# Kernel optimization log

Hardware: AMD Instinct MI355X
Metric: run time of the kernel (lower is better)

The kernel has to match this reference:

```python
import math
import jax, jax.numpy as jnp
from jax import lax

D_MODEL = 1024
BATCH = 4
SEQ = 4096
DEPTH = 2

CHUNK = 64
EPS = 1e-6
D_MIX = D_MODEL
CONV_K = 4

SSD_HEADS = 8
SSD_HEAD_DIM = 64
SSD_DIM = SSD_HEADS * SSD_HEAD_DIM
SSD_GROUPS = 2
SSD_STATE = 128
SSD_CONV_DIM = SSD_DIM + 2 * SSD_GROUPS * SSD_STATE

ATT_HEADS = 4
ATT_KV_HEADS = 2
ATT_HEAD_DIM = 64
ATT_DIM = ATT_HEADS * ATT_HEAD_DIM
ATT_KV_DIM = ATT_KV_HEADS * ATT_HEAD_DIM
WINDOW = 128
WIN_CHUNKS = WINDOW // CHUNK

GDN_HEADS = 4
GDN_HEAD_K = 64
GDN_HEAD_V = 64
GDN_KDIM = GDN_HEADS * GDN_HEAD_K
GDN_DIM = GDN_HEADS * GDN_HEAD_V
GDN_CONV_DIM = 2 * GDN_KDIM + GDN_DIM

FF = ((8 * D_MODEL // 3 + 255) // 256) * 256

IN_SIZES = (ATT_DIM, ATT_KV_DIM, ATT_KV_DIM,
            SSD_DIM, SSD_CONV_DIM, SSD_HEADS,
            GDN_CONV_DIM, GDN_DIM, GDN_HEADS, GDN_HEADS)
IN_COLS = sum(IN_SIZES)


def _offsets(sizes):
    out, acc = [], 0
    for s in sizes[:-1]:
        acc += s
        out.append(acc)
    return out


def rmsnorm(x, w):
    xf = x.astype(jnp.float32)
    y = xf * lax.rsqrt(jnp.mean(xf * xf, axis=-1, keepdims=True) + EPS)
    return (y * w.astype(jnp.float32)).astype(x.dtype)


def l2norm(x):
    return x * lax.rsqrt(jnp.sum(x * x, axis=-1, keepdims=True) + EPS)


def causal_dwconv(x, w, b=None):
    k = w.shape[0]
    t = x.shape[1]
    xp = jnp.pad(x, ((0, 0), (k - 1, 0), (0, 0)))
    y = xp[:, 0:t] * w[0]
    for i in range(1, k):
        y = y + xp[:, i:i + t] * w[i]
    if b is not None:
        y = y + b
    return y


def alibi_slopes(n):
    return 2.0 ** (-8.0 * jnp.arange(1, n + 1, dtype=jnp.float32) / n)


def lower_exp_diff(cs):
    n = cs.shape[-1]
    tril = jnp.tril(jnp.ones((n, n), dtype=bool))
    diff = cs[..., :, None] - cs[..., None, :]
    return jnp.where(tril, jnp.exp(jnp.where(tril, diff, 0.0)), 0.0)


def swa_sink_alibi(q, k, v, sinks):
    bsz, t = q.shape[0], q.shape[1]
    nc = t // CHUNK
    grp = ATT_HEADS // ATT_KV_HEADS
    band = (WIN_CHUNKS + 1) * CHUNK
    qc = q.reshape(bsz, nc, CHUNK, ATT_KV_HEADS, grp, ATT_HEAD_DIM)
    padw = ((0, 0), (WIN_CHUNKS * CHUNK, 0), (0, 0))
    kp = jnp.pad(k, padw).reshape(bsz, nc + WIN_CHUNKS, CHUNK, ATT_KV_HEADS, ATT_HEAD_DIM)
    vp = jnp.pad(v, padw).reshape(bsz, nc + WIN_CHUNKS, CHUNK, ATT_KV_HEADS, ATT_HEAD_DIM)
    kb = jnp.concatenate([kp[:, j:j + nc] for j in range(WIN_CHUNKS + 1)], axis=2)
    vb = jnp.concatenate([vp[:, j:j + nc] for j in range(WIN_CHUNKS + 1)], axis=2)
    s = jnp.einsum('bcikgd,bcjkd->bckgij', qc, kb).astype(jnp.float32) * (ATT_HEAD_DIM ** -0.5)
    qi = jnp.arange(CHUNK)[:, None]
    kj = jnp.arange(band)[None, :]
    dist = jnp.abs(qi + WIN_CHUNKS * CHUNK - kj).astype(jnp.float32)
    slopes = alibi_slopes(ATT_HEADS).reshape(ATT_KV_HEADS, grp)
    s = s - slopes[:, :, None, None] * dist
    key_chunk = jnp.arange(nc)[:, None] - WIN_CHUNKS + (jnp.arange(band) // CHUNK)[None, :]
    valid = key_chunk >= 0
    s = jnp.where(valid[None, :, None, None, None, :], s, -jnp.inf)
    sink = jnp.broadcast_to(sinks.astype(jnp.float32).reshape(1, 1, ATT_KV_HEADS, grp, 1, 1),
                            s.shape[:-1] + (1,))
    p = jax.nn.softmax(jnp.concatenate([s, sink], axis=-1), axis=-1)[..., :band]
    o = jnp.einsum('bckgij,bcjkd->bcikgd', p.astype(v.dtype), vb)
    return o.reshape(bsz, t, ATT_DIM)


def ssd_mixer(z, xbc, dt, conv_w, conv_b, dt_bias, a_log, d_skip, norm_w):
    bsz, t = xbc.shape[0], xbc.shape[1]
    nc = t // CHUNK
    hpg = SSD_HEADS // SSD_GROUPS
    xbc = jax.nn.silu(causal_dwconv(xbc, conv_w, conv_b)).astype(jnp.float32)
    xs, bm, cm = jnp.split(xbc, [SSD_DIM, SSD_DIM + SSD_GROUPS * SSD_STATE], axis=-1)
    xs = xs.reshape(bsz, t, SSD_HEADS, SSD_HEAD_DIM)
    bm = jnp.repeat(bm.reshape(bsz, t, SSD_GROUPS, SSD_STATE), hpg, axis=2)
    cm = jnp.repeat(cm.reshape(bsz, t, SSD_GROUPS, SSD_STATE), hpg, axis=2)
    dt = jax.nn.softplus(dt.astype(jnp.float32) + dt_bias.astype(jnp.float32))
    a = -jnp.exp(a_log.astype(jnp.float32))
    xc = (xs * dt[..., None]).reshape(bsz, nc, CHUNK, SSD_HEADS, SSD_HEAD_DIM)
    bc = bm.reshape(bsz, nc, CHUNK, SSD_HEADS, SSD_STATE)
    cc = cm.reshape(bsz, nc, CHUNK, SSD_HEADS, SSD_STATE)
    da = (dt * a).reshape(bsz, nc, CHUNK, SSD_HEADS).transpose(0, 3, 1, 2)
    a_cs = jnp.cumsum(da, axis=-1)
    lmat = lower_exp_diff(a_cs)
    scores = jnp.einsum('bclhn,bcshn->bhcls', cc, bc) * lmat
    y_diag = jnp.einsum('bhcls,bcshp->bclhp', scores, xc)
    decay_states = jnp.exp(a_cs[..., -1:] - a_cs)
    chunk_states = jnp.einsum('bclhn,bhcl,bclhp->bchpn', bc, decay_states, xc)
    chunk_decay = jnp.exp(a_cs[..., -1])

    def step(state, inp):
        new, dec = inp
        return state * dec[..., None, None] + new, state

    init = jnp.zeros((bsz, SSD_HEADS, SSD_HEAD_DIM, SSD_STATE), jnp.float32)
    _, prev = lax.scan(step, init, (chunk_states.transpose(1, 0, 2, 3, 4),
                                    chunk_decay.transpose(2, 0, 1)))
    prev = prev.transpose(1, 0, 2, 3, 4)
    y_off = jnp.einsum('bclhn,bchpn,bhcl->bclhp', cc, prev, jnp.exp(a_cs))
    y = (y_diag + y_off).reshape(bsz, t, SSD_HEADS, SSD_HEAD_DIM) + xs * d_skip.astype(jnp.float32)[:, None]
    g = y.reshape(bsz, t, SSD_DIM) * jax.nn.silu(z.astype(jnp.float32))
    g = g.reshape(bsz, t, SSD_GROUPS, SSD_DIM // SSD_GROUPS)
    g = g * lax.rsqrt(jnp.mean(g * g, axis=-1, keepdims=True) + EPS)
    return (g.reshape(bsz, t, SSD_DIM) * norm_w.astype(jnp.float32)).astype(z.dtype)


def gdn_mixer(qkv, z, b, a, conv_w, dt_bias, a_log, norm_w):
    bsz, t = qkv.shape[0], qkv.shape[1]
    nc = t // CHUNK
    qkv = jax.nn.silu(causal_dwconv(qkv, conv_w)).astype(jnp.float32)
    q, k, v = jnp.split(qkv, [GDN_KDIM, 2 * GDN_KDIM], axis=-1)
    q = l2norm(q.reshape(bsz, t, GDN_HEADS, GDN_HEAD_K)) * (GDN_HEAD_K ** -0.5)
    k = l2norm(k.reshape(bsz, t, GDN_HEADS, GDN_HEAD_K))
    v = v.reshape(bsz, t, GDN_HEADS, GDN_HEAD_V)
    beta = jax.nn.sigmoid(b.astype(jnp.float32))
    g = -jnp.exp(a_log.astype(jnp.float32)) * jax.nn.softplus(a.astype(jnp.float32) + dt_bias.astype(jnp.float32))

    def chunks(u):
        return u.reshape(bsz, nc, CHUNK, GDN_HEADS, u.shape[-1]).transpose(0, 3, 1, 2, 4)

    qc, kc, vc = chunks(q), chunks(k), chunks(v)
    betac = beta.reshape(bsz, nc, CHUNK, GDN_HEADS).transpose(0, 3, 1, 2)
    gc = jnp.cumsum(g.reshape(bsz, nc, CHUNK, GDN_HEADS).transpose(0, 3, 1, 2), axis=-1)
    decay = lower_exp_diff(gc)
    kbeta = kc * betac[..., None]
    strict = jnp.tril(jnp.einsum('bhcid,bhcjd->bhcij', kbeta, kc) * decay, -1)
    rhs = jnp.concatenate([vc * betac[..., None], kbeta * jnp.exp(gc)[..., None]], axis=-1)
    sol = lax.linalg.triangular_solve(strict, rhs, left_side=True, lower=True, unit_diagonal=True)
    u, w = jnp.split(sol, [GDN_HEAD_V], axis=-1)
    qk = jnp.einsum('bhcid,bhcjd->bhcij', qc, kc) * decay

    def step(state, inp):
        q_i, k_i, u_i, w_i, qk_i, g_i = inp
        v_new = u_i - jnp.einsum('bhld,bhde->bhle', w_i, state)
        o = (jnp.einsum('bhld,bhde->bhle', q_i * jnp.exp(g_i)[..., None], state)
             + jnp.einsum('bhls,bhse->bhle', qk_i, v_new))
        g_last = g_i[..., -1]
        state = (state * jnp.exp(g_last)[..., None, None]
                 + jnp.einsum('bhld,bhle->bhde', k_i * jnp.exp(g_last[..., None] - g_i)[..., None], v_new))
        return state, o

    xs = tuple(jnp.moveaxis(u_, 2, 0) for u_ in (qc, kc, u, w, qk, gc))
    init = jnp.zeros((bsz, GDN_HEADS, GDN_HEAD_K, GDN_HEAD_V), jnp.float32)
    _, o = lax.scan(step, init, xs)
    o = o.transpose(1, 0, 3, 2, 4).reshape(bsz, t, GDN_HEADS, GDN_HEAD_V)
    o = o * lax.rsqrt(jnp.mean(o * o, axis=-1, keepdims=True) + EPS) * norm_w.astype(jnp.float32)
    o = o * jax.nn.silu(z.astype(jnp.float32).reshape(bsz, t, GDN_HEADS, GDN_HEAD_V))
    return o.reshape(bsz, t, GDN_DIM).astype(z.dtype)


def setup_inputs(seed: int = 0) -> dict:
    key = jax.random.key(seed)
    ks = jax.random.split(key, 24)
    L = DEPTH

    def nrm(k, shape, scale):
        return jax.random.normal(k, shape, jnp.float32) * scale

    def gain(k, shape):
        return 1.0 + 0.05 * jax.random.normal(k, shape, jnp.float32)

    def dt_bias_init(k, shape):
        u = jax.random.uniform(k, shape, jnp.float32, math.log(1e-3), math.log(1e-1))
        dtv = jnp.exp(u)
        return dtv + jnp.log(-jnp.expm1(-dtv))

    def a_log_init(k, shape):
        return jnp.log(jax.random.uniform(k, shape, jnp.float32, 1.0, 16.0))

    return {
        "x": nrm(ks[0], (BATCH, SEQ, D_MODEL), 1.0),
        "pre_mix_norm": gain(ks[1], (L, D_MODEL)),
        "post_mix_norm": gain(ks[2], (L, D_MODEL)),
        "pre_ffn_norm": gain(ks[3], (L, D_MODEL)),
        "post_ffn_norm": gain(ks[4], (L, D_MODEL)),
        "w_in": nrm(ks[5], (L, D_MODEL, IN_COLS), D_MODEL ** -0.5),
        "w_out": nrm(ks[6], (L, D_MIX, D_MODEL), D_MIX ** -0.5),
        "attn_sinks": nrm(ks[7], (L, ATT_HEADS), 0.5),
        "ssd_conv_w": nrm(ks[8], (L, CONV_K, SSD_CONV_DIM), CONV_K ** -0.5),
        "ssd_conv_b": nrm(ks[9], (L, SSD_CONV_DIM), 0.01),
        "ssd_dt_bias": dt_bias_init(ks[10], (L, SSD_HEADS)),
        "ssd_A_log": a_log_init(ks[11], (L, SSD_HEADS)),
        "ssd_D": 1.0 + 0.1 * jax.random.normal(ks[12], (L, SSD_HEADS), jnp.float32),
        "ssd_norm_w": gain(ks[13], (L, SSD_DIM)),
        "gdn_conv_w": nrm(ks[14], (L, CONV_K, GDN_CONV_DIM), CONV_K ** -0.5),
        "gdn_dt_bias": dt_bias_init(ks[15], (L, GDN_HEADS)),
        "gdn_A_log": a_log_init(ks[16], (L, GDN_HEADS)),
        "gdn_norm_w": gain(ks[17], (L, GDN_HEAD_V)),
        "ffn_w_gate": nrm(ks[18], (L, D_MODEL, FF), D_MODEL ** -0.5),
        "ffn_w_up": nrm(ks[19], (L, D_MODEL, FF), D_MODEL ** -0.5),
        "ffn_w_down": nrm(ks[20], (L, FF, D_MODEL), FF ** -0.5),
    }


def reference(x, pre_mix_norm, post_mix_norm, pre_ffn_norm, post_ffn_norm, w_in, w_out,
              attn_sinks, ssd_conv_w, ssd_conv_b, ssd_dt_bias, ssd_A_log, ssd_D, ssd_norm_w,
              gdn_conv_w, gdn_dt_bias, gdn_A_log, gdn_norm_w, ffn_w_gate, ffn_w_up, ffn_w_down):
    offs = _offsets(IN_SIZES)
# ... rest of the reference not shown
```

## Files before the change

kernel.hip:

```cpp
#include <hip/hip_runtime.h>
#include <hip/hip_cooperative_groups.h>
#include <cstdio>
#include <cstdint>
namespace cg = cooperative_groups;
namespace pg8 {
#define PG8_LAS __attribute__((address_space(3)))
typedef unsigned short bf16_t;
typedef short bf16x8 __attribute__((ext_vector_type(8)));
typedef float f32x4 __attribute__((ext_vector_type(4)));
typedef unsigned u32x4 __attribute__((ext_vector_type(4)));
constexpr int BM = 256, BK = 64, HALF = 128, HTB = HALF * BK * 2  , STAGE_BYTES = 8 * HTB, NXCD = 8, WGM = 8;

__host__ __device__ __forceinline__ int lds_byte(int r, int c) { const int st = (r >> 4) * 2 + (c >> 5), rr = r & 15, cc = c & 31, ob = rr * 64 + cc * 2; return st * 1024 + (ob ^ (((ob >> 9) & 1) << 5)); }
__host__ __device__ __forceinline__ void stage_rc(int b, int& R, int& C) { const int st = b / 1024, sb = b % 1024, swz = sb ^ (((sb >> 9) & 1) << 5); R = (st >> 1) * 16 + swz / 64; C = (st & 1) * 32 + (swz % 64) / 2; }
__host__ __device__ __forceinline__ int perm32(int rho) { const int n = rho >> 4, i = rho & 15; return 8 * (i >> 2) + 4 * n + (i & 3); }

struct Unit { int pm, pn; };
struct Gemm { const bf16_t* A; const bf16_t* Bt; int M, N, K; };

struct StaticOrder {
    int nM, nN, nwg, G, c;
    __host__ __device__ void init(int M, int N, int G_, int c_) { nM = M / BM; nN = N / BM; nwg = nM * nN; G = G_; c = c_; }
    __host__ __device__ bool next(int i, Unit& u) const {
        const long L = (long)i * G + c; if (L >= nwg) return false;
// ... 323 lines not shown
    f32x4 nv[4]; u32x2 nv16[4]; u32x2 ntw[4];
#pragma unroll
    for (int j = 0; j < 4; ++j) { if (RB) nv16[j] = *((const u32x2*)(res16 + (size_t)gw * DM) + lane + 64 * j); else nv[j] = *((const f32x4*)(res + (size_t)gw * DM) + lane + 64 * j);
        if (MODE != 0) ntw[j] = *((const u32x2*)(tmp + (size_t)gw * DM) + lane + 64 * j); }
    for (int m = gw; m < MTOK; m += NGW) {
        f32x4 v[4]; u32x2 ctw[4];
#pragma unroll
        for (int j = 0; j < 4; ++j) { if (RB) v[j] = (f32x4){bflo(nv16[j].x), bfhi(nv16[j].x), bflo(nv16[j].y), bfhi(nv16[j].y)}; else v[j] = nv[j]; if (MODE != 0) ctw[j] = ntw[j]; }
        { const int mn = (m + NGW < MTOK) ? m + NGW : m;
#pragma unroll
            for (int j = 0; j < 4; ++j) { if (RB) nv16[j] = *((const u32x2*)(res16 + (size_t)mn * DM) + lane + 64 * j); else nv[j] = *((const f32x4*)(res + (size_t)mn * DM) + lane + 64 * j);
                if (MODE != 0) ntw[j] = *((const u32x2*)(tmp + (size_t)mn * DM) + lane + 64 * j); } }
        if (MODE != 0) {
            f32x4 t[4]; float ss = 0.f;
#pragma unroll
            for (int j = 0; j < 4; ++j) { const u32x2 tw = ctw[j]; t[j] = (f32x4){bflo(tw.x), bfhi(tw.x), bflo(tw.y), bfhi(tw.y)}; ss += (t[j].x * t[j].x + t[j].y * t[j].y) + (t[j].z * t[j].z + t[j].w * t[j].w); }
            const float rstd = rsqrtf(wave_sum(ss) * (1.0f / DM) + EPS);
#pragma unroll
            for (int j = 0; j < 4; ++j) { v[j] = v[j] + t[j] * rstd * wp[j];
                if (OB) { u32x2 o; o.x = pk2(v[j].x, v[j].y); o.y = pk2(v[j].z, v[j].w); *((u32x2*)(xout16 + (size_t)m * DM) + lane + 64 * j) = o; }
                else *((f32x4*)(xout + (size_t)m * DM) + lane + 64 * j) = v[j]; }
        }
        if (MODE != 3) {
            float ss = 0.f;
#pragma unroll
            for (int j = 0; j < 4; ++j) ss += (v[j].x * v[j].x + v[j].y * v[j].y) + (v[j].z * v[j].z + v[j].w * v[j].w);
            const float rstd = rsqrtf(wave_sum(ss) * (1.0f / DM) + EPS);
#pragma unroll
            for (int j = 0; j < 4; ++j) { v[j] = v[j] * rstd * wn[j];
                u32x2 o; o.x = pk2(v[j].x, v[j].y); o.y = pk2(v[j].z, v[j].w); *((u32x2*)(XN + (size_t)m * DM) + lane + 64 * j) = o; }
            if (MODE == 0 || MODE == 2) {
                float mine = 0.f;
#pragma unroll
                for (int c = 0; c < 16; ++c) { float s = 0.f; asm volatile("" ::: "memory");
#pragma unroll
                    for (int j = 0; j < 4; ++j) { const f32x4 w = *((const LAS f32x4*)(wsT + c * DM) + lane + 64 * j); s += (v[j].x * w.x + v[j].y * w.y) + (v[j].z * w.z + v[j].w * w.w); }
                    s = red16_sum(s); mine = ((lane & 15) == c) ? s : mine; }
                mine += __shfl_xor(mine, 16); mine += __shfl_xor(mine, 32);
                if (lane < 16) SMALL[(size_t)m * 16 + lane] = mine;
            }
        }
    }
}

DEV void attn_unit(const Params& p, int l, int u, LAS unsigned char* lds, int tid) {
    asm volatile("" : "+v"(tid));
    const int b = u >> 7, c = (u >> 1) & 63, kvh = u & 1, wave = tid >> 6, lane = tid & 63;
    const bf16* PROJ = (const bf16*)(p.ws + WS_PROJ); bf16* MIX = (bf16*)(p.ws + WS_MIX);
    LAS bf16* Qs = (LAS bf16*)lds;
    LAS bf16* Ks = Qs + 128 * 72;
    LAS bf16* Vt = Ks + 192 * 72;
    LAS bf16* Ps = Vt + 64 * 200;
    const size_t t0 = (size_t)b * SEQ + (size_t)c * CH;
    {
        u32x4 rq[2], rk[3], rv[3];
#pragma unroll
        for (int k = 0; k < 2; ++k) { const int idx = tid + k * 512, r = idx >> 3, v = idx & 7, g = r >> 6, i = r & 63;
            rq[k] = *(const u32x4*)(PROJ + (t0 + i) * NPROJ + kvh * 128 + g * 64 + v * 8); }
#pragma unroll
        for (int k = 0; k < 3; ++k) { const int idx = tid + k * 512, j = idx >> 3, v = idx & 7; const bool valid = (c - 2 + (j >> 6)) >= 0;
            rk[k] = (u32x4){0u, 0u, 0u, 0u}; rv[k] = rk[k];
            if (valid) { const bf16* rowp = PROJ + (size_t)((long)t0 - 128 + j) * NPROJ; rk[k] = *(const u32x4*)(rowp + 256 + kvh * 64 + v * 8); rv[k] = *(const u32x4*)(rowp + 384 + kvh * 64 + v * 8); } }
#pragma unroll
        for (int k = 0; k < 2; ++k) { const int idx = tid + k * 512, r = idx >> 3, v = idx & 7; *(LAS u32x4*)(Qs + r * 72 + v * 8) = rq[k]; }
#pragma unroll
        for (int k = 0; k < 3; ++k) { const int idx = tid + k * 512, j = idx >> 3, v = idx & 7; const u32x4 vv = rv[k];
            *(LAS u32x4*)(Ks + j * 72 + v * 8) = rk[k];
            LAS bf16* vt = Vt + (v * 8) * 200 + j;
            vt[0 * 200] = (bf16)(vv.x & 0xffffu); vt[1 * 200] = (bf16)(vv.x >> 16); vt[2 * 200] = (bf16)(vv.y & 0xffffu); vt[3 * 200] = (bf16)(vv.y >> 16);
            vt[4 * 200] = (bf16)(vv.z & 0xffffu); vt[5 * 200] = (bf16)(vv.z >> 16); vt[6 * 200] = (bf16)(vv.w & 0xffffu); vt[7 * 200] = (bf16)(vv.w >> 16); }
    }
    __syncthreads();
    {
        const int g = wave >> 2, h = kvh * 2 + g;
        const float slope = exp2f(-2.0f * (float)(h + 1)), sink = p.sinks[l * 4 + h];
        f32x4 s[12];
#pragma unroll
        for (int nt = 0; nt < 12; ++nt) s[nt] = mma_tile(Qs + wave * 16 * 72, 72, Ks + nt * 16 * 72, 72, 64, lane, (f32x4){0.f, 0.f, 0.f, 0.f});
#pragma unroll
        for (int j = 0; j < 4; ++j) {
            const int r = wave * 16 + (lane >> 4) * 4 + j, i = r & 63;
            float mx = sink;
#pragma unroll
            for (int nt = 0; nt < 12; ++nt) { const int jj = nt * 16 + (lane & 15);
                float val = s[nt][j] * 0.125f - slope * fabsf((float)(i + 128 - jj));
                if (c - 2 + (nt >> 2) < 0) val = -INFINITY;
                s[nt][j] = val; mx = fmaxf(mx, val); }
            mx = red16_max(mx);
            float sum = 0.f;
#pragma unroll
            for (int nt = 0; nt < 12; ++nt) { const float e = __expf(s[nt][j] - mx); s[nt][j] = e; sum += e; }
            sum = red16_sum(sum);
            sum += __expf(sink - mx);
            const float inv = frcp(sum);
#pragma unroll
            for (int nt = 0; nt < 12; ++nt) Ps[r * 200 + nt * 16 + (lane & 15)] = (bf16)f2bf(s[nt][j] * inv);
        }
    }
    __syncthreads();
#pragma unroll
    for (int nt = 0; nt < 4; ++nt) {
        const f32x4 acc = mma_tile(Vt + nt * 16 * 200, 200, Ps + wave * 16 * 200, 200, 192, lane, (f32x4){0.f, 0.f, 0.f, 0.f});
        const int r = wave * 16 + (lane & 15), g = r >> 6, i = r & 63, d0 = nt * 16 + (lane >> 4) * 4;
        u32x2 o; o.x = pk2(acc[0], acc[1]); o.y = pk2(acc[2], acc[3]);
        *(u32x2*)(MIX + (t0 + i) * DM + (kvh * 2 + g) * 64 + d0) = o;
    }
    __syncthreads();
}

template <int NCOLS> struct RawTile {
    static constexpr int VPR = NCOLS / 8, NV = 67 * VPR, NIT = (NV + 511) / 512;
    u32x4 r[NIT];
    DEV void issue(const bf16* PROJ, size_t t0, int c, int col0, int tid) {
#pragma unroll
        for (int k = 0; k < NIT; ++k) { const int idx = tid + k * 512, row = idx / VPR, v = idx % VPR;
            r[k] = (u32x4){0u, 0u, 0u, 0u};
            if (idx < NV && (c > 0 || row >= 3)) r[k] = *(const u32x4*)(PROJ + (size_t)((long)t0 - 3 + row) * NPROJ + col0 + v * 8); }
    }
    DEV void commit(LAS bf16* Raw, int rawld, int dcol0, int tid) const {
#pragma unroll
        for (int k = 0; k < NIT; ++k) { const int idx = tid + k * 512, row = idx / VPR, v = idx % VPR;
            if (idx < NV) *(LAS u32x4*)(Raw + row * rawld + dcol0 + v * 8) = r[k]; }
    }
};
DEV void ssd_p1_unit(const Params& p, int l, int u, LAS unsigned char* lds, int tid) {
    asm volatile("" : "+v"(tid));
    const int b = u >> 7, c = (u >> 1) & 63, g = u & 1, wave = tid >> 6, lane = tid & 63;
    const bf16* PROJ = (const bf16*)(p.ws + WS_PROJ);
    const float* SMALL = (const float*)(p.ws + WS_SMALL);
    float* ACS = (float*)(p.ws + WS_ACS); float* CDEC = (float*)(p.ws + WS_CDEC);
    bf16* STATES = (bf16*)(p.ws + WS_STATES); bf16* YPART = (bf16*)(p.ws + WS_YPART); bf16* CCONV = (bf16*)(p.ws + WS_CCONV);
    LAS bf16* XsT = (LAS bf16*)lds;
    LAS bf16* Bm = XsT + 4 * 64 * 72;
    LAS bf16* Cm = Bm + 64 * 136;
    LAS bf16* BmT = Cm + 64 * 136;
    LAS bf16* Sc = BmT + 128 * 72;
    LAS bf16* Raw = Sc;
    LAS float* dtS = (LAS float*)(Sc + 4 * 64 * 72);
    LAS float* acsS = dtS + 256;
    LAS float* fS = acsS + 256;
    const size_t t0 = (size_t)b * SEQ + (size_t)c * CH;
    RawTile<256> R1; RawTile<128> R2b, R2c;
    R1.issue(PROJ, t0, c, 1024 + g * 256, tid); R2b.issue(PROJ, t0, c, 1024 + 512 + g * 128, tid); R2c.issue(PROJ, t0, c, 1024 + 768 + g * 128, tid);
    if (tid < 256) {
        const int h = tid >> 6, hh = g * 4 + h;
        const float dt = softplus(SMALL[(t0 + lane) * 16 + hh] + p.sdt_bias[l * 8 + hh]);
        const float a = -expf(p.sA_log[l * 8 + hh]);
        const float acs = wave_incl_scan(dt * a, lane);
        const float alast = rdlane(acs, 63);
        dtS[tid] = dt; acsS[tid] = acs; fS[tid] = dt * expf(alast - acs);
        ACS[(t0 + lane) * 8 + hh] = acs;
        if (lane == 63) CDEC[((size_t)b * NCH + c) * 8 + hh] = expf(acs);
    }
    R1.commit(Raw, 256, 0, tid);
    __syncthreads();
    {
        const int ch = tid & 255, half = tid >> 8, chg = g * 256 + ch, h = ch >> 6, pp = ch & 63;
        const float* cw = p.sconv_w + (size_t)l * 4096 + chg; const float w0 = cw[0], w1 = cw[1024], w2 = cw[2048], w3 = cw[3072], bias = p.sconv_b[l * 1024 + chg];
        const int r0 = half * 32;
        float x0 = bf2f(Raw[(r0 + 0) * 256 + ch]), x1 = bf2f(Raw[(r0 + 1) * 256 + ch]), x2 = bf2f(Raw[(r0 + 2) * 256 + ch]);
        LAS bf16* dst = XsT + h * 64 * 72 + pp * 72 + r0;
        for (int r = 0; r < 32; ++r) { const float x3 = bf2f(Raw[(r0 + r + 3) * 256 + ch]);
            const float y = silu(w0 * x0 + w1 * x1 + w2 * x2 + w3 * x3 + bias);
            dst[r] = (bf16)f2bf(y); x0 = x1; x1 = x2; x2 = x3; }
    }
    __syncthreads();
    R2b.commit(Raw, 256, 0, tid); R2c.commit(Raw, 256, 128, tid);
    __syncthreads();
    {
        const int ch = tid & 255, half = tid >> 8, isC = ch >> 7, n = ch & 127, chg = 512 + isC * 256 + g * 128 + n;
        const float* cw = p.sconv_w + (size_t)l * 4096 + chg; const float w0 = cw[0], w1 = cw[1024], w2 = cw[2048], w3 = cw[3072], bias = p.sconv_b[l * 1024 + chg];
        const int r0 = half * 32;
        float x0 = bf2f(Raw[(r0 + 0) * 256 + ch]), x1 = bf2f(Raw[(r0 + 1) * 256 + ch]), x2 = bf2f(Raw[(r0 + 2) * 256 + ch]);
        for (int r = 0; r < 32; ++r) { const float x3 = bf2f(Raw[(r0 + r + 3) * 256 + ch]);
            const bf16 y = (bf16)f2bf(silu(w0 * x0 + w1 * x1 + w2 * x2 + w3 * x3 + bias));
            if (isC) Cm[(r0 + r) * 136 + n] = y; else { Bm[(r0 + r) * 136 + n] = y; BmT[n * 72 + r0 + r] = y; }
            x0 = x1; x1 = x2; x2 = x3; }
    }
    __syncthreads();
    for (int idx = tid; idx < 1024; idx += 512) { const int r = idx >> 4, v = idx & 15; *(u32x4*)(CCONV + (t0 + r) * 256 + g * 128 + v * 8) = *(const LAS u32x4*)(Cm + r * 136 + v * 8); }
#pragma unroll
    for (int ti = 0; ti < 2; ++ti) {
        const int tt = wave * 2 + ti, mt = tt >> 2, nt = tt & 3;
        f32x4 acc = (f32x4){0.f, 0.f, 0.f, 0.f};
        if (nt <= mt) acc = mma_tile(Bm + nt * 16 * 136, 136, Cm + mt * 16 * 136, 136, 128, lane, acc);
        const int lr = mt * 16 + (lane & 15), s0 = nt * 16 + (lane >> 4) * 4;
#pragma unroll
        for (int h = 0; h < 4; ++h) { const f32x4 as = *(const LAS f32x4*)(acsS + h * 64 + s0), ds = *(const LAS f32x4*)(dtS + h * 64 + s0); const float al = acsS[h * 64 + lr];
            float v[4];
#pragma unroll
            for (int j = 0; j < 4; ++j) v[j] = (s0 + j <= lr) ? acc[j] * __expf(al - as[j]) * ds[j] : 0.f;
            u32x2 o; o.x = pk2(v[0], v[1]); o.y = pk2(v[2], v[3]);
            *(LAS u32x2*)(Sc + h * 64 * 72 + lr * 72 + s0) = o; }
    }
    __syncthreads();
    {
        const int h = wave >> 1, hh = g * 4 + h; const float Dh = p.sD[l * 8 + hh];
#pragma unroll 2
        for (int ti = 0; ti < 8; ++ti) { const int tt = (wave & 1) * 8 + ti, mt = tt >> 2, nt = tt & 3;
            const f32x4 acc = mma_tile(XsT + h * 64 * 72 + nt * 16 * 72, 72, Sc + h * 64 * 72 + mt * 16 * 72, 72, 64, lane, (f32x4){0.f, 0.f, 0.f, 0.f});
            const int lr = mt * 16 + (lane & 15), p0 = nt * 16 + (lane >> 4) * 4;
            const LAS bf16* xp = XsT + h * 64 * 72 + p0 * 72 + lr;
            u32x2 o; o.x = pk2(acc[0] + Dh * bf2f(xp[0]), acc[1] + Dh * bf2f(xp[72])); o.y = pk2(acc[2] + Dh * bf2f(xp[144]), acc[3] + Dh * bf2f(xp[216]));
            *(u32x2*)(YPART + (t0 + lr) * 512 + hh * 64 + p0) = o; }
#pragma unroll
        for (int pi = 0; pi < 2; ++pi) { const int pt = (wave & 1) * 2 + pi;
            bf16x8 xf[2];
#pragma unroll
            for (int k = 0; k < 2; ++k) { const int l0 = k * 32 + (lane >> 4) * 8;
                const u32x4 xw = *(const LAS u32x4*)(XsT + h * 64 * 72 + (pt * 16 + (lane & 15)) * 72 + l0);
                const f32x4 f0 = *(const LAS f32x4*)(fS + h * 64 + l0), f1 = *(const LAS f32x4*)(fS + h * 64 + l0 + 4);
                u32x4 o; o.x = pk2(bflo(xw.x) * f0.x, bfhi(xw.x) * f0.y); o.y = pk2(bflo(xw.y) * f0.z, bfhi(xw.y) * f0.w);
                o.z = pk2(bflo(xw.z) * f1.x, bfhi(xw.z) * f1.y); o.w = pk2(bflo(xw.w) * f1.z, bfhi(xw.w) * f1.w);
                xf[k] = __builtin_bit_cast(bf16x8, o); }
            for (int nt = 0; nt < 8; ++nt) {
                f32x4 acc = (f32x4){0.f, 0.f, 0.f, 0.f};
#pragma unroll
                for (int k = 0; k < 2; ++k) { const bf16x8 bfr = *(const LAS bf16x8*)(BmT + (nt * 16 + (lane & 15)) * 72 + k * 32 + (lane >> 4) * 8);
                    acc = __builtin_amdgcn_mfma_f32_16x16x32_bf16(bfr, xf[k], acc, 0, 0, 0); }
                u32x2 o; o.x = pk2(acc[0], acc[1]); o.y = pk2(acc[2], acc[3]);
                *(u32x2*)(STATES + ((((size_t)b * NCH + c) * 8 + hh) * 64 + pt * 16 + (lane & 15)) * 128 + nt * 16 + (lane >> 4) * 4) = o; } }
    }
    __syncthreads();
}
DEV void ssd_scan_all(const Params& p, int bx, LAS unsigned char* lds, int tid) {
    asm volatile("" : "+v"(tid));
    bf16* STATES = (bf16*)(p.ws + WS_STATES); const float* CDEC = (const float*)(p.ws + WS_CDEC);
    LAS float* decS = (LAS float*)lds;
    const int idx = bx * 512 + tid, b = idx >> 15, rem = idx & 32767, hh = rem >> 12, pn2 = rem & 4095;
    if (tid < 64) decS[tid] = CDEC[((size_t)b * NCH + tid) * 8 + hh];
    unsigned* base = (unsigned*)(STATES + ((size_t)b * NCH * 8 + hh) * 8192) + pn2;
    unsigned nw[NCH];
#pragma unroll
    for (int c = 0; c < NCH; ++c) nw[c] = base[(size_t)c * 8 * 4096];
    __syncthreads();
    float s0 = 0.f, s1 = 0.f;
#pragma unroll
    for (int c = 0; c < NCH; ++c) { const float d = decS[c];
        base[(size_t)c * 8 * 4096] = pk2(s0, s1);
        s0 = s0 * d + bflo(nw[c]); s1 = s1 * d + bfhi(nw[c]); }
    __syncthreads();
}
DEV void ssd_p3_unit(const Params& p, int l, int u, LAS unsigned char* lds, int tid) {
    asm volatile("" : "+v"(tid));
    const int b = u >> 7, c = (u >> 1) & 63, g = u & 1, wave = tid >> 6, lane = tid & 63;
    const bf16* PROJ = (const bf16*)(p.ws + WS_PROJ); const float* ACS = (const float*)(p.ws + WS_ACS);
    const bf16* STATES = (const bf16*)(p.ws + WS_STATES); const bf16* YPART = (const bf16*)(p.ws + WS_YPART); const bf16* CCONV = (const bf16*)(p.ws + WS_CCONV);
    bf16* MIX = (bf16*)(p.ws + WS_MIX);
    LAS bf16* Cm = (LAS bf16*)lds;
    LAS bf16* Prev = Cm + 64 * 136;
    LAS float* Gb = (LAS float*)Prev;
    LAS float* acsS = (LAS float*)(Prev + 4 * 64 * 136);
    const size_t t0 = (size_t)b * SEQ + (size_t)c * CH;
    const int h = wave >> 1, hh = g * 4 + h;
    u32x4 rc[2], rp[8]; u32x2 ry[8], rz[8]; float racs = 0.f;
    f32x4 nw[8];
    { const f32x4* nwp = (const f32x4*)(p.snorm_w + (size_t)l * 512 + g * 256 + (tid & 7) * 32);
#pragma unroll
        for (int k = 0; k < 8; ++k) nw[k] = nwp[k]; }
#pragma unroll
    for (int k = 0; k < 2; ++k) { const int idx = tid + k * 512, r = idx >> 4, v = idx & 15; rc[k] = *(const u32x4*)(CCONV + (t0 + r) * 256 + g * 128 + v * 8); }
#pragma unroll
    for (int k = 0; k < 8; ++k) { const int idx = tid + k * 512, hq = idx >> 10, r = (idx >> 4) & 63, v = idx & 15;
        rp[k] = *(const u32x4*)(STATES + ((((size_t)b * NCH + c) * 8 + g * 4 + hq) * 64 + r) * 128 + v * 8); }
    if (tid < 256) racs = ACS[(t0 + (tid & 63)) * 8 + g * 4 + (tid >> 6)];
#pragma unroll
    for (int ti = 0; ti < 8; ++ti) { const int tt = (wave & 1) * 8 + ti, mt = tt >> 2, nt = tt & 3, lr = mt * 16 + (lane & 15), p0 = nt * 16 + (lane >> 4) * 4;
// ... 72 lines not shown
    float cwv[3][4];
#pragma unroll
    for (int seg = 0; seg < 3; ++seg) { const float* cw = p.gconv_w + (size_t)l * 3072 + seg * 256 + hg * 64 + lane; cwv[seg][0] = cw[0]; cwv[seg][1] = cw[768]; cwv[seg][2] = cw[1536]; cwv[seg][3] = cw[2304]; }
    if (wave == 0) {
        const float beta = frcp(1.0f + expf(-pf.sb));
        const float gg = -expf(p.gA_log[l * 4 + hg]) * softplus(pf.sa + p.gdt_bias[l * 4 + hg]);
        const float gc = wave_incl_scan(gg, lane);
        const float glast = rdlane(gc, 63), eg = expf(gc);
        betaS[lane] = beta; gcS[lane] = gc; scwS[lane] = beta * eg; egS[lane] = eg; kdS[lane] = expf(glast - gc);
        if (lane == 63) EGL[ub] = eg;
    }
#pragma unroll
    for (int k = 0; k < 4; ++k) { const int idx = tid + k * 512, row = idx / 24, rem = idx % 24;
        if (idx < 67 * 24) *(LAS u32x4*)(Raw + row * 192 + rem * 8) = pf.rr[k]; }
    __syncthreads();
    for (int rq_ = 0; rq_ < RG_CONV; ++rq_)
#pragma unroll
    for (int seg = 0; seg < 3; ++seg) {
        const float w0 = cwv[seg][0], w1 = cwv[seg][1], w2 = cwv[seg][2], w3 = cwv[seg][3];
        LAS float* dst = seg == 0 ? Qs : (seg == 1 ? Ks : Vs);
        const int r0 = wave * 8;
        float x0 = bf2f(Raw[(r0 + 0) * 192 + seg * 64 + lane]), x1 = bf2f(Raw[(r0 + 1) * 192 + seg * 64 + lane]), x2 = bf2f(Raw[(r0 + 2) * 192 + seg * 64 + lane]);
#pragma unroll
        for (int r = 0; r < 8; ++r) { const float x3 = bf2f(Raw[(r0 + r + 3) * 192 + seg * 64 + lane]);
            float y = silu(w0 * x0 + w1 * x1 + w2 * x2 + w3 * x3);
            if (seg < 2) { const float ss = wave_sum(y * y); y *= rsqrtf(ss + EPS); if (seg == 0) y *= 0.125f; }
            dst[(r0 + r) * 65 + lane] = y; x0 = x1; x1 = x2; x2 = x3; }
    }
    __syncthreads();
    for (int rq_ = 0; rq_ < RG_KK; ++rq_)
    {
        for (int t = wave; t < 20; t += 8) {
            const bool isqk = t >= 10; const int idx = isqk ? t - 10 : t;
            const int mt = idx >= 6 ? 3 : (idx >= 3 ? 2 : (idx >= 1 ? 1 : 0)), nt = idx - mt * (mt + 1) / 2;
            const LAS float* ap = (isqk ? Qs : Ks) + (mt * 16 + (lane & 15)) * 65 + (lane >> 4);
            const LAS float* bp = Ks + (nt * 16 + (lane & 15)) * 65 + (lane >> 4);
            f32x4 acc = (f32x4){0.f, 0.f, 0.f, 0.f};
#pragma unroll
            for (int ks = 0; ks < 16; ++ks) acc = __builtin_amdgcn_mfma_f32_16x16x4f32(ap[ks * 4], bp[ks * 4], acc, 0, 0, 0);
            const int j = nt * 16 + (lane & 15), i0 = mt * 16 + (lane >> 4) * 4; const float gj = gcS[j];
            float v[4];
#pragma unroll
            for (int jj = 0; jj < 4; ++jj) { const int i = i0 + jj; const float dec = (j <= i) ? __expf(gcS[i] - gj) : 0.f;
                v[jj] = isqk ? acc[jj] * dec : ((j < i) ? betaS[i] * acc[jj] * dec : 0.f); }
            if (!isqk) {
#pragma unroll
                for (int jj = 0; jj < 4; ++jj) Am[(i0 + jj) * 64 + j] = v[jj];
                *(LAS f32x4*)(At + j * 64 + i0) = (f32x4){v[0], v[1], v[2], v[3]};
            } else {
#pragma unroll
                for (int jj = 0; jj < 4; ++jj) GQK[(i0 + jj) * 64 + j] = (bf16)f2bf(v[jj]);
            }
        }
        { const int e0 = tid * 8, i = e0 >> 6, j = e0 & 63; if ((j >> 4) > (i >> 4)) *(u32x4*)(GQK + e0) = (u32x4){0u, 0u, 0u, 0u}; }
    }
    __syncthreads();
    if (unext >= 0) gdn_pre_issue(p, unext, tid, pf);
    for (int rq_ = 0; rq_ < RG_SOLVE; ++rq_) {
    if (wave == 7) {
        const int bb = lane >> 4, cc = lane & 15;
        f32x4 ar[16][4];
#pragma unroll
        for (int i = 1; i < 16; ++i)
#pragma unroll
            for (int q4 = 0; q4 < 4; ++q4) if (q4 * 4 < i) ar[i][q4] = *(const LAS f32x4*)(Am + (bb * 16 + i) * 64 + bb * 16 + q4 * 4);
        float x[16];
#pragma unroll
        for (int i = 0; i < 16; ++i) {
            float acc = (i == cc) ? 1.f : 0.f;
#pragma unroll
            for (int q4 = 0; q4 < 4; ++q4) if (q4 * 4 < i) { const f32x4 a = ar[i][q4];
                if (q4 * 4 + 0 < i) acc -= a.x * x[q4 * 4 + 0];
                if (q4 * 4 + 1 < i) acc -= a.y * x[q4 * 4 + 1];
                if (q4 * 4 + 2 < i) acc -= a.z * x[q4 * 4 + 2];
                if (q4 * 4 + 3 < i) acc -= a.w * x[q4 * 4 + 3]; }
            x[i] = acc;
            Dv[bb * 256 + i * 16 + cc] = acc;
        }
    } else {
#pragma unroll 4
        for (int e = tid; e < 4096; e += 448) { const int r = e >> 6, d = e & 63;
            if (rq_ == 0) GQE[e] = (bf16)f2bf(Qs[r * 65 + d] * egS[r]);
            GKDT[e] = (bf16)f2bf(Ks[d * 65 + r] * kdS[d]); }
    }
    __syncthreads();
    {
        const int col = wave * 16 + (lane & 15), q = lane >> 4;
        bf16* dstg = (col >= 64 ? GW : GU) + (col & 63);
        const int fr = lane & 15;
#pragma unroll
        for (int rb = 0; rb < 4; ++rb) {
            LAS float* rp = R + (16 * rb + 4 * q) * 128 + col;
            float rh[4];
#pragma unroll
            for (int k = 0; k < 4; ++k) { const int i = 16 * rb + 4 * q + k; rh[k] = (col < 64) ? Vs[i * 65 + col] * betaS[i] : Ks[i * 65 + col - 64] * scwS[i]; }
            if (rb > 0) {
                float af[12], xf[12];
#pragma unroll
                for (int ks = 0; ks < 4 * rb; ++ks) { af[ks] = Am[(16 * rb + fr) * 64 + 4 * ks + q]; xf[ks] = Xn[(4 * ks + q) * 128 + col]; }
                f32x4 pacc = (f32x4){0.f, 0.f, 0.f, 0.f};
#pragma unroll
                for (int ks = 0; ks < 4 * rb; ++ks) pacc = __builtin_amdgcn_mfma_f32_16x16x4f32(af[ks], xf[ks], pacc, 0, 0, 0);
                rh[0] -= pacc[0]; rh[1] -= pacc[1]; rh[2] -= pacc[2]; rh[3] -= pacc[3];
            }
            rp[0] = rh[0]; rp[128] = rh[1]; rp[256] = rh[2]; rp[384] = rh[3];
            asm volatile("s_waitcnt lgkmcnt(0)" ::: "memory");
            float df[4], rf[4];
// ... 196 lines not shown
            asm volatile("s_waitcnt vmcnt(0)" ::: "memory");
        }
    }
    __syncthreads();
}
__global__ void __launch_bounds__(512, 2) fwd_megakernel(Params p) {
    extern __shared__ __attribute__((aligned(16))) unsigned char lds_raw[];
    cg::grid_group grid = cg::this_grid();
    LAS unsigned char* lds = (LAS unsigned char*)lds_raw;
    const int tid = threadIdx.x, lane = tid & 63, wave = __builtin_amdgcn_readfirstlane(tid >> 6);
    const int G = gridDim.x, bx = blockIdx.x, gw = bx * 8 + wave, NGW = G * 8;
    bf16* XN = (bf16*)(p.ws + WS_XN); float* SMALL = (float*)(p.ws + WS_SMALL); bf16* TMP = (bf16*)(p.ws + WS_TMP);
    bf16* PROJ = (bf16*)(p.ws + WS_PROJ); bf16* MIX = (bf16*)(p.ws + WS_MIX); bf16* HB = (bf16*)(p.ws + WS_H);
    LAS float* wsT = (LAS float*)(lds + 69632);
    volatile LAS unsigned* misc = (volatile LAS unsigned*)(lds + 147200);
    if (tid < 4) misc[tid] = 0u;
    __syncthreads();
    XcdBarrier xbar = xcd_barrier_post((unsigned*)p.ws, misc);
#define GSYNC() xcd_barrier(xbar)

#define PHASE_IDS() int tidp = threadIdx.x; int lq = l; asm volatile("" : "+v"(tidp), "+s"(lq)); const int lanep = tidp & 63; const int wavep = __builtin_amdgcn_readfirstlane(tidp >> 6); const int gwp = bx * 8 + wavep; (void)lanep; (void)gwp; (void)lq
#pragma unroll 1
    for (int l = 0; l < DEPTH; ++l) {
        {
            PHASE_IDS();
            convert_weights(p, lq, lds, gwp, NGW, wavep, lanep);
            if (lq == 0) {
                stage_small(p, 0, wsT, tidp);
                __syncthreads();
                rowpass<0>(p.x, nullptr, nullptr, p.pre_mix, nullptr, XN, SMALL, wsT, gwp, NGW, lanep);
            }
        }
        if (l == 0) grid.sync(); else GSYNC();
#ifdef REP_SYNC
        for (int rep = 0; rep < REP_SYNC; ++rep) GSYNC();
#endif
        {
            pg8::Gemm g{XN, (const bf16*)(p.ws + WS_WIN), MTOK, NPROJ, DM}; pg8::StaticOrder S; S.init(MTOK, NPROJ, G, bx);
            pg8::EpiStoreBf16 E{PROJ, NPROJ};
            for (int rg_ = 0; rg_ < REP_GEMM; ++rg_) { if (rg_) GSYNC(); pg8::gemm_phase<pg8::EpiStoreBf16, pg8::StaticOrder, true, true>(lds, g, S, E); }
        }
        GSYNC();
        {
            PHASE_IDS();
            for (int rep = 0; rep < REP_C; ++rep) { if (rep) GSYNC();
            GdnPF pf; if (bx < 1024) gdn_pre_issue(p, bx, tidp, pf);
            for (int u = bx; u < 1024; u += G) gdn_pre_unit(p, lq, u, (u + G < 1024) ? u + G : -1, lds, tidp, pf); }
        }
        GSYNC();
        {
            PHASE_IDS();
            for (int rep = 0; rep < REP_D; ++rep) { if (rep) GSYNC();
            if (bx < 32) { for (int r2 = 0; r2 < REP_DS; ++r2) gdn_scan_block(p, bx, lds, tidp); }
            else { for (int u = bx - 32; u < 1024; u += G - 32) { if (u < 512) { for (int r2 = 0; r2 < REP_P1; ++r2) ssd_p1_unit(p, lq, u, lds, tidp); } else { for (int r2 = 0; r2 < REP_ATT; ++r2) attn_unit(p, lq, u - 512, lds, tidp); } } } }
        }
        GSYNC();
        {
            PHASE_IDS();
            for (int vb = bx; vb < 256; vb += G) ssd_scan_all(p, vb, lds, tidp);
            gdn_post(p, lq, gwp, NGW, lanep);
        }
        GSYNC();
        {
            PHASE_IDS();
            for (int rep = 0; rep < REP_E; ++rep) {
                if (rep) GSYNC();
                for (int u = bx; u < 512; u += G) ssd_p3_unit(p, lq, u, lds, tidp);
            }
        }
        GSYNC();
        {
            pg8::Gemm g{MIX, (const bf16*)(p.ws + WS_WOUT), MTOK, DM, DM}; pg8::StaticOrder S; S.init(MTOK, DM, G, bx);
            pg8::EpiStoreBf16 E{TMP, DM};
            for (int rg_ = 0; rg_ < REP_GEMM; ++rg_) { if (rg_) GSYNC(); pg8::gemm_phase<pg8::EpiStoreBf16, pg8::StaticOrder, true, true>(lds, g, S, E); }
        }
        GSYNC();
        {
            PHASE_IDS();
            rowpass<1, false, true>(lq == 0 ? p.x : p.out, TMP, p.post_mix + (size_t)lq * DM, p.pre_ffn + (size_t)lq * DM, p.ws + WS_X1, XN, nullptr, wsT, gwp, NGW, lanep);
        }
        GSYNC();
        {
            pg8::Gemm g{XN, (const bf16*)(p.ws + WS_WGU), MTOK, 2 * FF, DM}; pg8::StaticOrder S; S.init(MTOK, 2 * FF, G, bx);
            pg8::EpiSwiGLU E{HB, FF};
            for (int rg_ = 0; rg_ < REP_GEMM; ++rg_) { if (rg_) GSYNC(); pg8::gemm_phase<pg8::EpiSwiGLU, pg8::StaticOrder, true, true>(lds, g, S, E); }
        }
        GSYNC();
        {
            pg8::Gemm g{HB, (const bf16*)(p.ws + WS_WDN), MTOK, DM, FF}; pg8::StaticOrder S; S.init(MTOK, DM, G, bx);
            pg8::EpiStoreBf16 E{TMP, DM};
            for (int rg_ = 0; rg_ < REP_GEMM; ++rg_) { if (rg_) GSYNC(); pg8::gemm_phase<pg8::EpiStoreBf16, pg8::StaticOrder, true, true>(lds, g, S, E); }
        }
        GSYNC();
        {
            PHASE_IDS();
            if (lq + 1 < DEPTH) {
                stage_small(p, lq + 1, wsT, tidp);
                __syncthreads();
                rowpass<2, true, false>(p.ws + WS_X1, TMP, p.post_ffn + (size_t)lq * DM, p.pre_mix + (size_t)(lq + 1) * DM, p.out, XN, SMALL, wsT, gwp, NGW, lanep);
                __syncthreads();
            } else {
                rowpass<3, true, false>(p.ws + WS_X1, TMP, p.post_ffn + (size_t)lq * DM, nullptr, p.out, nullptr, nullptr, wsT, gwp, NGW, lanep);
            }
        }
    }
}

// ... 23 lines not shown
```

Measured before the change: 1.342 ms.

## Prefetch next SSD phase-1 unit's inputs and rebalance SSD/attention work split

ssd_p1 is split into an issue step and a compute step. The next unit's raw x-tile and dt inputs are loaded into registers while the current unit is still computing, hiding global-load latency across units. Conv weights, bias and D are hoisted to the start of each unit, and a few loops get unroll pragmas. When the grid has 256 blocks, the SSD phase-1 and attention units get a fixed per-block assignment instead of the shared strided loop, which raises register pressure and adds a grid-size special case.

Measured after the change: 1.334 ms. Within noise of the previous version (-0.6%).

```diff
diff --git a/kernel.hip b/kernel.hip
--- a/kernel.hip
+++ b/kernel.hip
@@ -399,6 +399,7 @@
     LAS bf16* Vt = Ks + 192 * 72;
     LAS bf16* Ps = Vt + 64 * 200;
     const size_t t0 = (size_t)b * SEQ + (size_t)c * CH;
+    const float sink = p.sinks[l * 4 + kvh * 2 + (wave >> 2)];
     {
         u32x4 rq[2], rk[3], rv[3];
 #pragma unroll
@@ -420,7 +421,7 @@
     __syncthreads();
     {
         const int g = wave >> 2, h = kvh * 2 + g;
-        const float slope = exp2f(-2.0f * (float)(h + 1)), sink = p.sinks[l * 4 + h];
+        const float slope = exp2f(-2.0f * (float)(h + 1));
         f32x4 s[12];
 #pragma unroll
         for (int nt = 0; nt < 12; ++nt) s[nt] = mma_tile(Qs + wave * 16 * 72, 72, Ks + nt * 16 * 72, 72, 64, lane, (f32x4){0.f, 0.f, 0.f, 0.f});
@@ -470,7 +471,15 @@
             if (idx < NV) *(LAS u32x4*)(Raw + row * rawld + dcol0 + v * 8) = r[k]; }
     }
 };
-DEV void ssd_p1_unit(const Params& p, int l, int u, LAS unsigned char* lds, int tid) {
+struct P1PF { RawTile<256> R1; float sm; };
+DEV void ssd_p1_issue(const Params& p, int u, int tid, P1PF& pf) {
+    const int b = u >> 7, c = (u >> 1) & 63, g = u & 1, lane = tid & 63;
+    const bf16* PROJ = (const bf16*)(p.ws + WS_PROJ); const float* SMALL = (const float*)(p.ws + WS_SMALL);
+    const size_t t0 = (size_t)b * SEQ + (size_t)c * CH;
+    pf.R1.issue(PROJ, t0, c, 1024 + g * 256, tid);
+    pf.sm = 0.f; if (tid < 256) pf.sm = SMALL[(t0 + lane) * 16 + g * 4 + (tid >> 6)];
+}
+DEV void ssd_p1_unit(const Params& p, int l, int u, int unext, LAS unsigned char* lds, int tid, P1PF& pf) {
     asm volatile("" : "+v"(tid));
     const int b = u >> 7, c = (u >> 1) & 63, g = u & 1, wave = tid >> 6, lane = tid & 63;
     const bf16* PROJ = (const bf16*)(p.ws + WS_PROJ);
@@ -487,11 +496,17 @@
     LAS float* acsS = dtS + 256;
     LAS float* fS = acsS + 256;
     const size_t t0 = (size_t)b * SEQ + (size_t)c * CH;
-    RawTile<256> R1; RawTile<128> R2b, R2c;
-    R1.issue(PROJ, t0, c, 1024 + g * 256, tid); R2b.issue(PROJ, t0, c, 1024 + 512 + g * 128, tid); R2c.issue(PROJ, t0, c, 1024 + 768 + g * 128, tid);
+    RawTile<128> R2b, R2c;
+    R2b.issue(PROJ, t0, c, 1024 + 512 + g * 128, tid); R2c.issue(PROJ, t0, c, 1024 + 768 + g * 128, tid);
+    float cw1[5], cw2[5];
+    { const int ch = tid & 255, chg1 = g * 256 + ch, chg2 = 512 + (ch >> 7) * 256 + g * 128 + (ch & 127);
+      const float* c1 = p.sconv_w + (size_t)l * 4096 + chg1; const float* c2 = p.sconv_w + (size_t)l * 4096 + chg2;
+      cw1[0] = c1[0]; cw1[1] = c1[1024]; cw1[2] = c1[2048]; cw1[3] = c1[3072]; cw1[4] = p.sconv_b[l * 1024 + chg1];
+      cw2[0] = c2[0]; cw2[1] = c2[1024]; cw2[2] = c2[2048]; cw2[3] = c2[3072]; cw2[4] = p.sconv_b[l * 1024 + chg2]; }
+    const float Dh = p.sD[l * 8 + g * 4 + (wave >> 1)];
     if (tid < 256) {
         const int h = tid >> 6, hh = g * 4 + h;
-        const float dt = softplus(SMALL[(t0 + lane) * 16 + hh] + p.sdt_bias[l * 8 + hh]);
+        const float dt = softplus(pf.sm + p.sdt_bias[l * 8 + hh]);
         const float a = -expf(p.sA_log[l * 8 + hh]);
         const float acs = wave_incl_scan(dt * a, lane);
         const float alast = rdlane(acs, 63);
@@ -499,26 +514,29 @@
         ACS[(t0 + lane) * 8 + hh] = acs;
         if (lane == 63) CDEC[((size_t)b * NCH + c) * 8 + hh] = expf(acs);
     }
-    R1.commit(Raw, 256, 0, tid);
+    pf.R1.commit(Raw, 256, 0, tid);
     __syncthreads();
     {
         const int ch = tid & 255, half = tid >> 8, chg = g * 256 + ch, h = ch >> 6, pp = ch & 63;
-        const float* cw = p.sconv_w + (size_t)l * 4096 + chg; const float w0 = cw[0], w1 = cw[1024], w2 = cw[2048], w3 = cw[3072], bias = p.sconv_b[l * 1024 + chg];
+        const float w0 = cw1[0], w1 = cw1[1], w2 = cw1[2], w3 = cw1[3], bias = cw1[4]; (void)chg;
         const int r0 = half * 32;
         float x0 = bf2f(Raw[(r0 + 0) * 256 + ch]), x1 = bf2f(Raw[(r0 + 1) * 256 + ch]), x2 = bf2f(Raw[(r0 + 2) * 256 + ch]);
         LAS bf16* dst = XsT + h * 64 * 72 + pp * 72 + r0;
+#pragma unroll 8
         for (int r = 0; r < 32; ++r) { const float x3 = bf2f(Raw[(r0 + r + 3) * 256 + ch]);
             const float y = silu(w0 * x0 + w1 * x1 + w2 * x2 + w3 * x3 + bias);
             dst[r] = (bf16)f2bf(y); x0 = x1; x1 = x2; x2 = x3; }
     }
     __syncthreads();
     R2b.commit(Raw, 256, 0, tid); R2c.commit(Raw, 256, 128, tid);
+    if (unext >= 0) ssd_p1_issue(p, unext, tid, pf);
     __syncthreads();
     {
         const int ch = tid & 255, half = tid >> 8, isC = ch >> 7, n = ch & 127, chg = 512 + isC * 256 + g * 128 + n;
-        const float* cw = p.sconv_w + (size_t)l * 4096 + chg; const float w0 = cw[0], w1 = cw[1024], w2 = cw[2048], w3 = cw[3072], bias = p.sconv_b[l * 1024 + chg];
+        const float w0 = cw2[0], w1 = cw2[1], w2 = cw2[2], w3 = cw2[3], bias = cw2[4]; (void)chg;
         const int r0 = half * 32;
         float x0 = bf2f(Raw[(r0 + 0) * 256 + ch]), x1 = bf2f(Raw[(r0 + 1) * 256 + ch]), x2 = bf2f(Raw[(r0 + 2) * 256 + ch]);
+#pragma unroll 8
         for (int r = 0; r < 32; ++r) { const float x3 = bf2f(Raw[(r0 + r + 3) * 256 + ch]);
             const bf16 y = (bf16)f2bf(silu(w0 * x0 + w1 * x1 + w2 * x2 + w3 * x3 + bias));
             if (isC) Cm[(r0 + r) * 136 + n] = y; else { Bm[(r0 + r) * 136 + n] = y; BmT[n * 72 + r0 + r] = y; }
@@ -542,7 +560,7 @@
     }
     __syncthreads();
     {
-        const int h = wave >> 1, hh = g * 4 + h; const float Dh = p.sD[l * 8 + hh];
+        const int h = wave >> 1, hh = g * 4 + h;
 #pragma unroll 2
         for (int ti = 0; ti < 8; ++ti) { const int tt = (wave & 1) * 8 + ti, mt = tt >> 2, nt = tt & 3;
             const f32x4 acc = mma_tile(XsT + h * 64 * 72 + nt * 16 * 72, 72, Sc + h * 64 * 72 + mt * 16 * 72, 72, 64, lane, (f32x4){0.f, 0.f, 0.f, 0.f});
@@ -560,6 +578,7 @@
                 u32x4 o; o.x = pk2(bflo(xw.x) * f0.x, bfhi(xw.x) * f0.y); o.y = pk2(bflo(xw.y) * f0.z, bfhi(xw.y) * f0.w);
                 o.z = pk2(bflo(xw.z) * f1.x, bfhi(xw.z) * f1.y); o.w = pk2(bflo(xw.w) * f1.z, bfhi(xw.w) * f1.w);
                 xf[k] = __builtin_bit_cast(bf16x8, o); }
+#pragma unroll 2
             for (int nt = 0; nt < 8; ++nt) {
                 f32x4 acc = (f32x4){0.f, 0.f, 0.f, 0.f};
 #pragma unroll
@@ -738,7 +757,8 @@
                 for (int jj = 0; jj < 4; ++jj) GQK[(i0 + jj) * 64 + j] = (bf16)f2bf(v[jj]);
             }
         }
-        { const int e0 = tid * 8, i = e0 >> 6, j = e0 & 63; if ((j >> 4) > (i >> 4)) *(u32x4*)(GQK + e0) = (u32x4){0u, 0u, 0u, 0u}; }
+        { const int e0 = tid * 8, i = e0 >> 6, j = e0 & 63; const unsigned zz = (unsigned)tid >> 31;
+          if ((j >> 4) > (i >> 4)) *(u32x4*)(GQK + e0) = (u32x4){zz, zz, zz, zz}; }
     }
     __syncthreads();
     if (unext >= 0) gdn_pre_issue(p, unext, tid, pf);
@@ -1041,7 +1061,14 @@
             PHASE_IDS();
             for (int rep = 0; rep < REP_D; ++rep) { if (rep) GSYNC();
             if (bx < 32) { for (int r2 = 0; r2 < REP_DS; ++r2) gdn_scan_block(p, bx, lds, tidp); }
-            else { for (int u = bx - 32; u < 1024; u += G - 32) { if (u < 512) { for (int r2 = 0; r2 < REP_P1; ++r2) ssd_p1_unit(p, lq, u, lds, tidp); } else { for (int r2 = 0; r2 < REP_ATT; ++r2) attn_unit(p, lq, u - 512, lds, tidp); } } } }
+            else if (G == 256) {
+                const int vb = bx - 32;
+                { P1PF pf; ssd_p1_issue(p, vb, tidp, pf);
+                  for (int u = vb; u < 512; u += 224) ssd_p1_unit(p, lq, u, (u + 224 < 512) ? u + 224 : -1, lds, tidp, pf); }
+                if (vb < 64) attn_unit(p, lq, vb, lds, tidp);
+                else { for (int a = vb; a < 512; a += 160) attn_unit(p, lq, a, lds, tidp); }
+            }
+            else { for (int u = bx - 32; u < 1024; u += G - 32) { if (u < 512) { P1PF pf; ssd_p1_issue(p, u, tidp, pf); ssd_p1_unit(p, lq, u, -1, lds, tidp, pf); } else { for (int r2 = 0; r2 < REP_ATT; ++r2) attn_unit(p, lq, u - 512, lds, tidp); } } } }
         }
         GSYNC();
         {
```
